# Kernel tuning notes

Measured on AMD Instinct MI355X. Metric: run time of the kernel, lower is better.

The kernel has to match this reference:

```python
import math
import jax
import jax.numpy as jnp
from jax import lax

D_MODEL = 1024
BATCH = 16
SEQ = 256
DEPTH = 4
DEC_BATCH = 4
DEC_SEQ = 2048
PAST_LEN = 256

GRID_W = 64
F32 = jnp.float32

MLA_HEADS = 8
QK_NOPE = 64
QK_ROPE = 32
QK_HEAD = QK_NOPE + QK_ROPE
V_HEAD = 64
Q_RANK = 256
KV_RANK = 128
ROPE_THETA = 10000.0
Q_BLOCK = 128

SSD_HEADS = 4
SSD_HEAD_DIM = 64
SSD_INNER = SSD_HEADS * SSD_HEAD_DIM
SSD_GROUPS = 2
SSD_STATE = 64
SSD_CONV = 5
SSD_CHUNK = 128

CM_CH = 256
CM_WIDTH = 31

D_FF = -(-8 * D_MODEL // (3 * 256)) * 256
N_MOD = 6

MLA_IN = Q_RANK + KV_RANK + QK_ROPE
SSD_XBC = SSD_INNER + 2 * SSD_GROUPS * SSD_STATE
SSD_IN = SSD_INNER + SSD_XBC + 2 * SSD_HEADS
CM_IN = 2 * CM_CH
OFF_SSD = MLA_IN
OFF_CM = MLA_IN + SSD_IN
IN_WIDTH = OFF_CM + CM_IN
MIX_WIDTH = MLA_HEADS * V_HEAD + SSD_INNER + CM_CH


def rmsnorm(x, g, eps=1e-6):
    xf = x.astype(F32)
    y = xf * lax.rsqrt(jnp.mean(xf * xf, axis=-1, keepdims=True) + eps)
    return (y * g.astype(F32)).astype(x.dtype)


def layernorm(x, g, b, eps=1e-5):
    xf = x.astype(F32)
    mu = jnp.mean(xf, axis=-1, keepdims=True)
    var = jnp.mean(jnp.square(xf - mu), axis=-1, keepdims=True)
    y = (xf - mu) * lax.rsqrt(var + eps)
    return (y * g.astype(F32) + b.astype(F32)).astype(x.dtype)


def dwconv(x, w, b):
    k = w.shape[0]
    y = lax.conv_general_dilated(x, w[:, None, :].astype(x.dtype), (1,), [(k // 2, k // 2)],
                                 dimension_numbers=('NWC', 'WIO', 'NWC'),
                                 feature_group_count=x.shape[-1])
    return y + b


def rope_tables(t):
    rows = t // GRID_W
    row = jnp.repeat(jnp.arange(rows), GRID_W).astype(F32)
    col = (jnp.arange(rows * GRID_W) % GRID_W).astype(F32)
    nf = QK_ROPE // 4
    inv = ROPE_THETA ** (-jnp.arange(nf, dtype=F32) / nf)
    ang = jnp.stack([row[:, None] * inv, col[:, None] * inv], axis=1)
    return jnp.cos(ang), jnp.sin(ang)


def apply_rope(x, cos, sin):
    xf = x.astype(F32).reshape(x.shape[:-1] + (2, 2, QK_ROPE // 4))
    x1, x2 = xf[..., 0, :], xf[..., 1, :]
    c, s = cos[:, None], sin[:, None]
    out = jnp.stack([x1 * c - x2 * s, x2 * c + x1 * s], axis=-2)
    return out.reshape(x.shape).astype(x.dtype)


def block_attention(q, k, v):
    b, tq, h, dk = q.shape
    nb = tq // Q_BLOCK
    scale = dk ** -0.5
    qb = q.reshape(b, nb, Q_BLOCK, h, dk).transpose(1, 0, 2, 3, 4)

    def one_block(qi):
        s = jnp.einsum('bqhd,bkhd->bhqk', qi, k).astype(F32) * scale
        p = jax.nn.softmax(s, axis=-1).astype(v.dtype)
        return jnp.einsum('bhqk,bkhd->bqhd', p, v)

    o = lax.map(one_block, qb)
    return o.transpose(1, 0, 2, 3, 4).reshape(b, tq, h, v.shape[-1])


def mla_kv(ckv, kr_h, w_ukv):
    b, t, _ = ckv.shape
    kv = (ckv @ w_ukv).reshape(b, t, MLA_HEADS, QK_NOPE + V_HEAD)
    k = jnp.concatenate([kv[..., :QK_NOPE],
                         jnp.broadcast_to(kr_h, (b, t, MLA_HEADS, QK_ROPE))], axis=-1)
    return k, kv[..., QK_NOPE:]


def mla_mixer(comb, lp, rope, ctx):
    b, t, _ = comb.shape
    q = rmsnorm(comb[..., :Q_RANK], lp['g_q']) @ lp['w_uq']
    q = q.reshape(b, t, MLA_HEADS, QK_HEAD)
    ckv = rmsnorm(comb[..., Q_RANK:Q_RANK + KV_RANK], lp['g_kv'])
    kr = comb[..., Q_RANK + KV_RANK:MLA_IN]
    q_nope, q_rope = q[..., :QK_NOPE], q[..., QK_NOPE:]
    kr_h = kr[:, :, None, :]
    if rope is not None:
        q_rope = apply_rope(q_rope, *rope)
        kr_h = apply_rope(kr_h, *rope)
    q = jnp.concatenate([q_nope, q_rope], axis=-1)
    k, v = mla_kv(ckv, kr_h, lp['w_ukv'])
    if ctx is not None:
        k_c, v_c = mla_kv(ctx[0], ctx[1][:, :, None, :], lp['w_ukv'])
        k = jnp.concatenate([k_c, k], axis=1)
        v = jnp.concatenate([v_c, v], axis=1)
    o = block_attention(q, k, v).reshape(b, t, MLA_HEADS * V_HEAD)
    return o, ckv, kr


def ssd_scan(x, dt, bm, cm, a, h0):
    bsz, t, h, p = x.shape
    n = bm.shape[-1]
    nc = t // SSD_CHUNK
    L = SSD_CHUNK
    xf = (x.astype(F32) * dt[..., None]).reshape(bsz, nc, L, h, p)
    bf = bm.astype(F32).reshape(bsz, nc, L, h, n)
    cf = cm.astype(F32).reshape(bsz, nc, L, h, n)
    acs = jnp.cumsum((dt * a).reshape(bsz, nc, L, h).transpose(0, 3, 1, 2), axis=-1)
    lower = jnp.tril(jnp.ones((L, L), bool))
    seg = jnp.exp(jnp.where(lower, acs[..., :, None] - acs[..., None, :], -jnp.inf))
    y_diag = jnp.einsum('bclhn,bcshn,bhcls,bcshp->bclhp', cf, bf, seg, xf)
    decay_to_end = jnp.exp(acs[..., -1:] - acs)
    chunk_states = jnp.einsum('bclhn,bhcl,bclhp->bchpn', bf, decay_to_end, xf)
    chunk_decay = jnp.exp(acs[..., -1])

    def step(hc, inp):
        s_c, d_c = inp
        return d_c[:, :, None, None] * hc + s_c, hc

    h_fin, h_in = lax.scan(step, h0.astype(F32),
                           (chunk_states.transpose(1, 0, 2, 3, 4), chunk_decay.transpose(2, 0, 1)))
    y_off = jnp.einsum('bclhn,cbhpn,bhcl->bclhp', cf, h_in, jnp.exp(acs))
    y = (y_diag + y_off).reshape(bsz, t, h, p)
    return y.astype(x.dtype), h_fin.astype(h0.dtype)


def ssd_mixer(comb, lp, h0):
    b, t, _ = comb.shape
    z = comb[..., :SSD_INNER]
    xbc = jax.nn.silu(dwconv(comb[..., SSD_INNER:SSD_INNER + SSD_XBC], lp['ssd_conv_w'], lp['ssd_conv_b']))
    xs = xbc[..., :SSD_INNER].reshape(b, t, SSD_HEADS, SSD_HEAD_DIM)
    gn = SSD_GROUPS * SSD_STATE
    rep = SSD_HEADS // SSD_GROUPS
    bm = jnp.repeat(xbc[..., SSD_INNER:SSD_INNER + gn].reshape(b, t, SSD_GROUPS, SSD_STATE), rep, axis=2)
    cm = jnp.repeat(xbc[..., SSD_INNER + gn:].reshape(b, t, SSD_GROUPS, SSD_STATE), rep, axis=2)
    dt_raw = comb[..., SSD_INNER + SSD_XBC:].reshape(b, t, 2, SSD_HEADS)
    y = jnp.zeros_like(xs)
    finals = []
    for d in range(2):
        dt = jax.nn.softplus(dt_raw[:, :, d].astype(F32) + lp['ssd_dt_bias'][d].astype(F32))
        a = -jnp.exp(lp['ssd_a_log'][d].astype(F32))
        args = (xs, dt, bm, cm)
        if d == 1:
            args = tuple(jnp.flip(u, axis=1) for u in args)
        yd, hd = ssd_scan(*args, a, h0[:, d])
        if d == 1:
            yd = jnp.flip(yd, axis=1)
        y = y + yd + lp['ssd_d'][d][:, None] * xs
        finals.append(hd)
    y = y.reshape(b, t, SSD_INNER)
    y = rmsnorm(y * jax.nn.silu(z), lp['ssd_norm_g'])
    return y, jnp.stack(finals, axis=1)


def conv_module(comb, lp):
    g = comb[..., :CM_CH] * jax.nn.sigmoid(comb[..., CM_CH:])
    g = dwconv(g, lp['cm_conv_w'], lp['cm_conv_b'])
    return jax.nn.silu(layernorm(g, lp['cm_ln_g'], lp['cm_ln_b']))


def layer(x, cond, lp, rope=None, ctx=None):
    mod = (jax.nn.silu(cond) @ lp['w_ada'] + lp['b_ada'])[:, None, :]
    sh1, sc1, g1, sh2, sc2, g2 = jnp.split(mod, N_MOD, axis=-1)
    h = rmsnorm(x, lp['g_mix']) * (1 + sc1) + sh1
    comb = h @ lp['w_in']
    attn, ckv, kr = mla_mixer(comb[..., :MLA_IN], lp, rope, None if ctx is None else ctx[:2])
    if ctx is None:
        h0 = jnp.zeros((x.shape[0], 2, SSD_HEADS, SSD_HEAD_DIM, SSD_STATE), x.dtype)
    else:
        h0 = ctx[2]
    ssm, h_fin = ssd_mixer(comb[..., OFF_SSD:OFF_CM], lp, h0)
    conv = conv_module(comb[..., OFF_CM:], lp)
    mixed = jnp.concatenate([attn, ssm, conv], axis=-1)
    x = x + g1 * (mixed @ lp['w_out'])
    h = rmsnorm(x, lp['g_ffn']) * (1 + sc2) + sh2
    ff = (jax.nn.silu(h @ lp['w_gate']) * (h @ lp['w_up'])) @ lp['w_down']
    x = x + g2 * ff
    return x, ckv, kr, h_fin


def setup_inputs(seed: int = 0) -> dict:
    key = jax.random.key(seed)
    ks = jax.random.split(key, 32)
    L = DEPTH

    def nrm(k, shape, s):
        return jax.random.normal(k, shape, F32) * s

    def gain(k, shape):
        return 1.0 + 0.02 * jax.random.normal(k, shape, F32)

    dt0 = jnp.exp(jax.random.uniform(ks[17], (L, 2, SSD_HEADS), F32,
                                     minval=math.log(1e-3), maxval=math.log(1e-1)))
    return dict(
        x_prompt=nrm(ks[0], (BATCH, SEQ, D_MODEL), 1.0),
        x_sample=nrm(ks[1], (DEC_BATCH, DEC_SEQ, D_MODEL), 1.0),
        c=nrm(ks[2], (DEC_BATCH, D_MODEL), 1.0),
        cache_ckv=nrm(ks[3], (DEC_BATCH, L, PAST_LEN, KV_RANK), 1.0),
        cache_krope=nrm(ks[4], (DEC_BATCH, L, PAST_LEN, QK_ROPE), 1.0),
        state_ssd=nrm(ks[5], (DEC_BATCH, L, 2, SSD_HEADS, SSD_HEAD_DIM, SSD_STATE), 0.5),
        c_ctx=nrm(ks[6], (D_MODEL,), 1.0),
        w_ada=nrm(ks[7], (L, D_MODEL, N_MOD * D_MODEL), 0.5 * D_MODEL ** -0.5),
        b_ada=nrm(ks[8], (L, N_MOD * D_MODEL), 0.02),
        g_mix=gain(ks[9], (L, D_MODEL)),
        w_in=nrm(ks[10], (L, D_MODEL, IN_WIDTH), D_MODEL ** -0.5),
        g_q=gain(ks[11], (L, Q_RANK)),
        w_uq=nrm(ks[12], (L, Q_RANK, MLA_HEADS * QK_HEAD), Q_RANK ** -0.5),
        g_kv=gain(ks[13], (L, KV_RANK)),
        w_ukv=nrm(ks[14], (L, KV_RANK, MLA_HEADS * (QK_NOPE + V_HEAD)), KV_RANK ** -0.5),
        ssd_conv_w=nrm(ks[15], (L, SSD_CONV, SSD_XBC), SSD_CONV ** -0.5),
        ssd_conv_b=nrm(ks[16], (L, SSD_XBC), 0.02),
        ssd_dt_bias=dt0 + jnp.log(-jnp.expm1(-dt0)),
        ssd_a_log=jnp.log(jax.random.uniform(ks[18], (L, 2, SSD_HEADS), F32, minval=1.0, maxval=16.0)),
        ssd_d=gain(ks[19], (L, 2, SSD_HEADS)),
        ssd_norm_g=gain(ks[20], (L, SSD_INNER)),
        cm_conv_w=nrm(ks[21], (L, CM_WIDTH, CM_CH), CM_WIDTH ** -0.5),
        cm_conv_b=nrm(ks[22], (L, CM_CH), 0.02),
        cm_ln_g=gain(ks[23], (L, CM_CH)),
        cm_ln_b=nrm(ks[24], (L, CM_CH), 0.02),
        w_out=nrm(ks[25], (L, MIX_WIDTH, D_MODEL), MIX_WIDTH ** -0.5),
        g_ffn=gain(ks[26], (L, D_MODEL)),
        w_gate=nrm(ks[27], (L, D_MODEL, D_FF), D_MODEL ** -0.5),
        w_up=nrm(ks[28], (L, D_MODEL, D_FF), D_MODEL ** -0.5),
        w_down=nrm(ks[29], (L, D_FF, D_MODEL), D_FF ** -0.5),
        g_final=gain(ks[30], (D_MODEL,)),
    )


def reference(x_prompt, x_sample, c, cache_ckv, cache_krope, state_ssd, c_ctx, w_ada, b_ada,
              g_mix, w_in, g_q, w_uq, g_kv, w_ukv, ssd_conv_w, ssd_conv_b, ssd_dt_bias,
              ssd_a_log, ssd_d, ssd_norm_g, cm_conv_w, cm_conv_b, cm_ln_g, cm_ln_b, w_out,
              g_ffn, w_gate, w_up, w_down, g_final):
    rope = rope_tables(x_sample.shape[1])
# ... rest of the reference not shown
```

## Files before the change

### kernel.hip

```cpp
#include <hip/hip_runtime.h>
#include <hip/hip_cooperative_groups.h>
#include <stdint.h>
#include <stdio.h>
namespace cg = cooperative_groups;

#ifndef USE_CG_SYNC
#define USE_CG_SYNC 0
#endif

#define DI __device__ __forceinline__
#define LAS __attribute__((address_space(3)))
typedef unsigned short u16;
typedef __bf16 bf2_t __attribute__((ext_vector_type(2)));
typedef float f2_t __attribute__((ext_vector_type(2)));
using bf16x8 = __attribute__((ext_vector_type(8))) short;
using s16x4 = __attribute__((ext_vector_type(4))) short;
using f32x4 = __attribute__((ext_vector_type(4))) float;
using u32x4 = __attribute__((ext_vector_type(4))) unsigned;
using u32x2 = __attribute__((ext_vector_type(2))) unsigned;

#define MFMA(a, b, c) __builtin_amdgcn_mfma_f32_16x16x32_bf16((a), (b), (c), 0, 0, 0)

constexpr int NTOK = 12288, NCTX = 4096, KVROWS = 13312;
constexpr int INW = 1704, INWP = 1792, DFF = 2816;
constexpr size_t O_CKV = 12582912, O_KR = 14680064, O_SSD = 15204352;
constexpr int LDS_MAIN = 131072;
constexpr int LDS_BYTES = LDS_MAIN + 64;
constexpr int NTHREADS = 512;

struct P {
  const float *x_prompt, *x_sample, *c, *cache_ckv, *cache_krope, *state_ssd, *c_ctx, *w_ada, *b_ada, *g_mix, *w_in,
      *g_q, *w_uq, *g_kv, *w_ukv, *ssd_conv_w, *ssd_conv_b, *ssd_dt_bias, *ssd_a_log, *ssd_d, *ssd_norm_g, *cm_conv_w,
      *cm_conv_b, *cm_ln_g, *cm_ln_b, *w_out, *g_ffn, *w_gate, *w_up, *w_down, *g_final;
  float* out;
  unsigned* bar;
  unsigned* ctr;
  u16 *wt_in, *wt_uq, *wt_ukv, *wt_out, *wt_gu, *wt_down;
  float *mod, *ropec, *ropes;
  u16* hb;
  u16* comb;
  u16* act;
  u16 *qn, *ckvn, *qbuf, *knope, *vt, *krope;
  float *xbc, *dtb, *ydir;
};

typedef const __attribute__((address_space(4))) P CP;
DI CP& get_params() {
  unsigned long long kp = (unsigned long long)__builtin_amdgcn_kernarg_segment_ptr();
  asm volatile("" : "+s"(kp));
  return *(CP*)kp;
}
DI int opaque_tid() { int t = threadIdx.x; asm volatile("" : "+v"(t)); return t; }

DI unsigned pack2(float a, float b) {
  f2_t v = {a, b};
  bf2_t r = __builtin_convertvector(v, bf2_t);
  return __builtin_bit_cast(unsigned, r);
}
DI u16 f2bf(float a) { return (u16)(pack2(a, 0.f) & 0xffffu); }
DI float bf2f(u16 v) { return __uint_as_float(((unsigned)v) << 16); }
DI float frcp(float x) { return __builtin_amdgcn_rcpf(x); }
DI float xrow16_max(float x) {
  auto s = __builtin_amdgcn_permlane16_swap(__float_as_uint(x), __float_as_uint(x), false, false);
  x = fmaxf(__uint_as_float(s[0]), __uint_as_float(s[1]));
  auto t = __builtin_amdgcn_permlane32_swap(__float_as_uint(x), __float_as_uint(x), false, false);
  return fmaxf(__uint_as_float(t[0]), __uint_as_float(t[1]));
}
DI float xrow16_sum(float x) {
  auto s = __builtin_amdgcn_permlane16_swap(__float_as_uint(x), __float_as_uint(x), false, false);
  x = __uint_as_float(s[0]) + __uint_as_float(s[1]);
  auto t = __builtin_amdgcn_permlane32_swap(__float_as_uint(x), __float_as_uint(x), false, false);
  return __uint_as_float(t[0]) + __uint_as_float(t[1]);
}
template <int CTRL> DI float dppf(float x) {
  return __builtin_bit_cast(float, __builtin_amdgcn_mov_dpp(__builtin_bit_cast(int, x), CTRL, 0xf, 0xf, true));
}
DI float wave_sum(float x) {
  x += dppf<0xB1>(x);
  x += dppf<0x4E>(x);
  x += dppf<0x141>(x);
  x += dppf<0x128>(x);
  return xrow16_sum(x);
}
DI float sigmoidf(float x) { return frcp(1.f + __expf(-x)); }
DI float siluf(float x) { return x * frcp(1.f + __expf(-x)); }

#define XB_TMO      128
#define XB_XCNT(j)  (256  + 64 * (j))
#define XB_XSUB(j)  (1280 + 64 * (j))
#define XB_XGEN(j)  (2304 + 64 * (j))
#define XB_TOP      3328
#define XB_TOPGEN   3392
#define XB_SPIN_CAP (1u << 20)
DI unsigned xb_ld(unsigned* p) { return __hip_atomic_load(p, __ATOMIC_RELAXED, __HIP_MEMORY_SCOPE_AGENT); }
DI unsigned xb_add(unsigned* p, unsigned v) { return __hip_atomic_fetch_add(p, v, __ATOMIC_RELAXED, __HIP_MEMORY_SCOPE_AGENT); }
DI unsigned xb_xcc_id() { return (unsigned)__builtin_amdgcn_s_getreg((3 << 11) | 20) & 0xFu; }
#define XB_SPIN(cond, bar) do { unsigned _sp = 0; while (cond) { __builtin_amdgcn_s_sleep(1); \
    if ((++_sp & 255u) == 0u) { if (xb_ld(&(bar)[XB_TMO])) break; if (_sp > XB_SPIN_CAP) { atomicAdd(&(bar)[XB_TMO], 1u); break; } } } } while (0)
struct XcdBarrier { unsigned* bar; unsigned x; volatile LAS unsigned* st; };
DI XcdBarrier xcd_barrier_post(unsigned* bar, volatile LAS unsigned* st) {
  XcdBarrier b; b.bar = bar; b.x = xb_xcc_id(); b.st = st;
  if (threadIdx.x == 0) (void)xb_add(&bar[XB_XCNT(b.x)], 1u);
  return b;
}
DI void xcd_barrier_complete(unsigned* bar, unsigned x, unsigned& nloc, unsigned& nx) {
  const unsigned G = gridDim.x * gridDim.y * gridDim.z;
  unsigned sum, cnt, mine, sp = 0u;
  for (;;) {
    sum = 0u; cnt = 0u; mine = 0u;
#pragma unroll
    for (unsigned j = 0; j < 16; ++j) { const unsigned c = xb_ld(&bar[XB_XCNT(j)]); sum += c; cnt += (c > 0u) ? 1u : 0u; mine = (j == x) ? c : mine; }
    if (sum == G) break;
    __builtin_amdgcn_s_sleep(1);
    if ((++sp & 255u) == 0u) { if (xb_ld(&bar[XB_TMO])) break; if (sp > XB_SPIN_CAP) { atomicAdd(&bar[XB_TMO], 1u); break; } }
  }
  nloc = mine > 0u ? mine : 1u; nx = cnt > 0u ? cnt : 1u;
}
DI void xcd_barrier(const XcdBarrier& b0) {
  asm volatile("s_waitcnt vmcnt(0)" ::: "memory");
  __syncthreads();
  if (threadIdx.x == 0) {
    XcdBarrier b; b.bar = get_params().bar; b.x = xb_xcc_id(); b.st = b0.st;
    unsigned* bar = b.bar;
    __builtin_amdgcn_s_waitcnt(0);
    unsigned nloc = b.st[0], nx = b.st[1];
    if (nloc == 0u) { xcd_barrier_complete(bar, b.x, nloc, nx); b.st[0] = nloc; b.st[1] = nx; }
    const unsigned old = xb_add(&bar[XB_XSUB(b.x)], 1u);
    const unsigned gen = old / nloc;
    if (old + 1u == (gen + 1u) * nloc) {
      __builtin_amdgcn_fence(__ATOMIC_RELEASE, "agent");
      asm volatile("s_waitcnt vmcnt(0)" ::: "memory");
      const unsigned og = xb_add(&bar[XB_TOP], 1u);
      const unsigned tg = og / nx;
      if (og + 1u == (tg + 1u) * nx) xb_add(&bar[XB_TOPGEN], 1u);
      else XB_SPIN(xb_ld(&bar[XB_TOPGEN]) == tg, bar);
      __builtin_amdgcn_fence(__ATOMIC_ACQUIRE, "agent");
      xb_add(&bar[XB_XGEN(b.x)], 1u);
      asm volatile("s_waitcnt vmcnt(0)" ::: "memory");
    } else {
      XB_SPIN(xb_ld(&bar[XB_XGEN(b.x)]) == gen, bar);
      __builtin_amdgcn_fence(__ATOMIC_ACQUIRE, "agent");
      asm volatile("s_waitcnt vmcnt(0)" ::: "memory");
    }
  }
  __syncthreads();
}

enum { E_COMB = 0, E_Q = 1, E_KV = 2, E_RES = 3, E_SWIGLU = 4 };

DI int lds_byte(int r, int c) {
  const int st = (r >> 4) * 2 + (c >> 5), ob = (r & 15) * 64 + (c & 31) * 2;
  return st * 1024 + (ob ^ (((ob >> 9) & 1) << 5));
}
DI void stage_rc(int b, int& R, int& C) {
  const int st = b >> 10, sb = b & 1023, swz = sb ^ (((sb >> 9) & 1) << 5);
  R = (st >> 1) * 16 + swz / 64;
  C = (st & 1) * 32 + (swz % 64) / 2;
}
DI void tile_rc(int t, int nM, int nN, int& pm, int& pn) {
  const int nwg = nM * nN;
  const int q = nwg / 8, r = nwg % 8, xcd = t % 8, off = t / 8;
  const int w = (xcd < r ? xcd * (q + 1) : r * (q + 1) + (xcd - r) * q) + off;
  const int nig = 8 * nN, gid = w / nig, fm = gid * 8;
  const int gsz = (nM - fm) < 8 ? (nM - fm) : 8;
  pm = fm + ((w % nig) % gsz);
  pn = (w % nig) / gsz;
}

DI u32x4 widen16(u32x2 a, u32x2 b) {
  auto s0 = __builtin_amdgcn_permlane16_swap(a[0], b[0], false, false);
  auto s1 = __builtin_amdgcn_permlane16_swap(a[1], b[1], false, false);
  u32x4 r = {s0[0], s1[0], s0[1], s1[1]};
  return r;
}

template <int EPI, int MT>
DI void gemm_epilogue(CP& p, int l, const f32x4 (&acc)[MT][4], int mb, int nb, int goff, int fr, int fq) {
  if (EPI == E_COMB || EPI == E_Q || EPI == E_SWIGLU) {
    const int tsel = fq & 1, csel = (fq >> 1) * 8;
// ... 433 lines not shown
      for (int j = 0; j < 5; ++j) {
        acc += w.cw[i][j] * cr[(j - 2) * PSTR + 672 + c];
      }
      p.xbc[(size_t)tok * 512 + c] = siluf(acc);
    }
  }
  if (lane < 8) {
    const float x = cr[1184 + lane] + w.dtb;
    const float sp = x > 20.f ? x : log1pf(expf(x));
    p.dtb[(size_t)tok * 8 + lane] = sp;
  }
}

DI void prep_tile(CP& p, int l, int ti, char* smem) {
  const int tid = opaque_tid(), wave = tid >> 6;
  int base, t0, T;
  if (ti < 256) { base = (ti >> 4) * 256; t0 = (ti & 15) * 16; T = 256; }
  else { const int j = ti - 256; base = NCTX + (j >> 7) * 2048; t0 = (j & 127) * 16; T = 2048; }
  LAS float* sr = (LAS float*)smem;
  const int lane = tid & 63;
  PrepW pw;
  prep_load_w(p, l, lane, pw);
  __syncthreads();
  u32x4 stg[6];
#pragma unroll
  for (int i = 0; i < 6; ++i) {
    const int idx = tid + i * 512;
    const int row = idx / 149, c8 = idx - row * 149;
    const int t = t0 - 2 + row;
    stg[i] = (u32x4){0u, 0u, 0u, 0u};
    if (idx < 2980 && t >= 0 && t < T) stg[i] = *(const u32x4*)(p.comb + (size_t)(base + t) * INW + c8 * 8);
  }
#pragma unroll
  for (int i = 0; i < 6; ++i) {
    const int idx = tid + i * 512;
    const int row = idx / 149, c8 = idx - row * 149;
    if (idx < 2980) {
      f32x4 lo, hi;
      lo[0] = __uint_as_float(stg[i][0] << 16); lo[1] = __uint_as_float(stg[i][0] & 0xffff0000u);
      lo[2] = __uint_as_float(stg[i][1] << 16); lo[3] = __uint_as_float(stg[i][1] & 0xffff0000u);
      hi[0] = __uint_as_float(stg[i][2] << 16); hi[1] = __uint_as_float(stg[i][2] & 0xffff0000u);
      hi[2] = __uint_as_float(stg[i][3] << 16); hi[3] = __uint_as_float(stg[i][3] & 0xffff0000u);
      *(LAS f32x4*)(sr + row * PSTR + c8 * 8) = lo;
      *(LAS f32x4*)(sr + row * PSTR + c8 * 8 + 4) = hi;
    }
  }
  __syncthreads();
#pragma unroll
  for (int i = 0; i < 2; ++i) {
    const int tt = wave * 2 + i;
    prep_row(p, l, base + t0 + tt, sr + (tt + 2) * PSTR, pw, lane);
  }
}

DI void cm_tile(CP& p, int l, int ti, char* smem) {
  const int tid = opaque_tid(), lane = tid & 63, wave = tid >> 6;
  int base, t0, T;
  if (ti < 128) { base = (ti >> 3) * 256; t0 = (ti & 7) * 32; T = 256; }
  else { const int j = ti - 128; base = NCTX + (j >> 6) * 2048; t0 = (j & 63) * 32; T = 2048; }
  LAS float* sg = (LAS float*)smem;
  LAS float* so = sg + 62 * 256;
  const int c = tid & 255, half = tid >> 8;
  float w[31];
#pragma unroll
  for (int j = 0; j < 31; ++j) w[j] = p.cm_conv_w[(size_t)(l * 31 + j) * 256 + c];
  const float bias = p.cm_conv_b[l * 256 + c];
  __syncthreads();
  {
    u32x4 ra[4], rb[4];
#pragma unroll
    for (int i = 0; i < 4; ++i) {
      const int idx = tid + i * 512;
      const int r = idx >> 5, c8 = idx & 31;
      const int t = t0 - 15 + r;
      ra[i] = (u32x4){0u, 0u, 0u, 0u}; rb[i] = (u32x4){0u, 0u, 0u, 0u};
      if (idx < 62 * 32 && t >= 0 && t < T) {
        const u16* cr = p.comb + (size_t)(base + t) * INW;
        ra[i] = *(const u32x4*)(cr + 1192 + c8 * 8);
        rb[i] = *(const u32x4*)(cr + 1448 + c8 * 8);
      }
    }
#pragma unroll
    for (int i = 0; i < 4; ++i) {
      const int idx = tid + i * 512;
      const int r = idx >> 5, c8 = idx & 31;
      if (idx < 62 * 32) {
        f32x4 lo, hi;
#pragma unroll
        for (int q = 0; q < 2; ++q) {
          lo[2 * q] = __uint_as_float(ra[i][q] << 16) * sigmoidf(__uint_as_float(rb[i][q] << 16));
          lo[2 * q + 1] = __uint_as_float(ra[i][q] & 0xffff0000u) * sigmoidf(__uint_as_float(rb[i][q] & 0xffff0000u));
          hi[2 * q] = __uint_as_float(ra[i][q + 2] << 16) * sigmoidf(__uint_as_float(rb[i][q + 2] << 16));
          hi[2 * q + 1] = __uint_as_float(ra[i][q + 2] & 0xffff0000u) * sigmoidf(__uint_as_float(rb[i][q + 2] & 0xffff0000u));
        }
        *(LAS f32x4*)(sg + r * 256 + c8 * 8) = lo;
        *(LAS f32x4*)(sg + r * 256 + c8 * 8 + 4) = hi;
      }
    }
  }
  __syncthreads();
#pragma unroll 1
  for (int t4 = 0; t4 < 4; ++t4) {
    const int tb = half * 16 + t4 * 4;
    float a0 = bias, a1 = bias, a2 = bias, a3 = bias;
#pragma unroll
    for (int j = 0; j < 34; ++j) {
      const float x = sg[(tb + j) * 256 + c];
      if (j < 31) a0 += w[j] * x;
      if (j >= 1 && j < 32) a1 += w[j - 1] * x;
      if (j >= 2 && j < 33) a2 += w[j - 2] * x;
      if (j >= 3) a3 += w[j - 3] * x;
    }
    so[tb * 256 + c] = a0;
    so[(tb + 1) * 256 + c] = a1;
    so[(tb + 2) * 256 + c] = a2;
    so[(tb + 3) * 256 + c] = a3;
  }
  __syncthreads();
  {
    float lg[4], lb[4];
#pragma unroll
    for (int i = 0; i < 4; ++i) { lg[i] = p.cm_ln_g[l * 256 + lane + 64 * i]; lb[i] = p.cm_ln_b[l * 256 + lane + 64 * i]; }
#pragma unroll
    for (int tt = 0; tt < 4; ++tt) {
      const int t = wave * 4 + tt;
      float v[4];
      float sm = 0.f;
#pragma unroll
      for (int i = 0; i < 4; ++i) { v[i] = so[t * 256 + lane + 64 * i]; sm += v[i]; }
      const float mean = wave_sum(sm) * (1.f / 256.f);
      float q = 0.f;
#pragma unroll
      for (int i = 0; i < 4; ++i) { const float d = v[i] - mean; q += d * d; }
      const float var = wave_sum(q) * (1.f / 256.f);
      const float rstd = rsqrtf(var + 1e-5f);
#pragma unroll
      for (int i = 0; i < 4; ++i) {
        const int cc = lane + 64 * i;
        float y = (v[i] - mean) * rstd * lg[i] + lb[i];
        y = siluf(y);
        p.hb[(size_t)(base + t0 + t) * 1024 + 768 + cc] = f2bf(y);
      }
    }
  }
}

DI void ssd_item(CP& p, int l, int seq, int h, int dir, char* smem) {
  const int tid = opaque_tid(), lane = tid & 63, wave = tid >> 6, lr = lane & 15, g = lane >> 4;
  const int rt = wave & 3, ch = wave >> 2;
  const bool lat = seq >= 16;
  const int b = lat ? seq - 16 : seq;
  const int T = lat ? 2048 : 256;
  const int qbase = lat ? NCTX + b * 2048 : b * 256;
  u16* sC = (u16*)smem;
  u16* sB = sC + 64 * 72;
  u16* sBt = sB + 64 * 72;
  u16* sXt = sBt + 64 * 72;
  u16* sXw = sXt + 64 * 72;
  u16* sM = sXw + 64 * 72;
  u16* sH = sM + 64 * 72;
  float* sdtA = (float*)(sH + 64 * 72);
  float* sacsA = sdtA + 2048;
  float* swA = sacsA + 2048;
  const float Aneg = -expf(p.ssd_a_log[(l * 2 + dir) * 4 + h]);
  const int grp = h >> 1;
  f32x4 hacc[2];
  if (lat) {
    const float* src = p.state_ssd + ((size_t)(((b * 4 + l) * 2 + dir) * 4 + h)) * 4096;
#pragma unroll
    for (int n2 = 0; n2 < 2; ++n2) hacc[n2] = *(const f32x4*)(src + (rt * 16 + lr) * 64 + (ch * 2 + n2) * 16 + g * 4);
  } else {
#pragma unroll
    for (int n2 = 0; n2 < 2; ++n2) hacc[n2] = (f32x4){0.f, 0.f, 0.f, 0.f};
  }
  __syncthreads();
#pragma unroll
  for (int n2 = 0; n2 < 2; ++n2) {
    u32x2 pk = {pack2(hacc[n2][0], hacc[n2][1]), pack2(hacc[n2][2], hacc[n2][3])};
    *(u32x2*)(sH + (rt * 16 + lr) * 72 + (ch * 2 + n2) * 16 + g * 4) = pk;
  }
  const int nch = T >> 6;
  {
    float dv[4];
#pragma unroll
    for (int i = 0; i < 4; ++i) {
      const int cq = wave + 8 * i;
      dv[i] = cq < nch ? p.dtb[(size_t)(qbase + cq * 64 + lane) * 8 + dir * 4 + h] : 0.f;
    }
#pragma unroll
    for (int i = 0; i < 4; ++i) {
      const int cq = wave + 8 * i;
      float sc = dv[i] * Aneg;
      if (!dir) {
#pragma unroll
        for (int o = 1; o < 64; o <<= 1) { const float tv = __shfl_up(sc, o); if (lane >= o) sc += tv; }
      } else {
#pragma unroll
        for (int o = 1; o < 64; o <<= 1) { const float tv = __shfl_down(sc, o); if (lane + o < 64) sc += tv; }
      }
      const float tot = __shfl(sc, dir ? 0 : 63);
      if (cq < nch) { sdtA[cq * 64 + lane] = dv[i]; sacsA[cq * 64 + lane] = sc; swA[cq * 64 + lane] = __expf(tot - sc) * dv[i]; }
    }
  }
  const int e = lane;
  const int r = tid >> 3, cc = (tid & 7) * 8;
  float xs[8], bs[8];
  f32x4 cv[2], bv[2];
  {
    const int c0 = dir ? nch - 1 : 0;
    const float* rowp = p.xbc + (size_t)(qbase + c0 * 64 + wave * 8) * 512;
#pragma unroll
    for (int i = 0; i < 8; ++i) {
      xs[i] = rowp[i * 512 + h * 64 + e];
      bs[i] = rowp[i * 512 + 256 + grp * 64 + e];
    }
    const float* rowq = p.xbc + (size_t)(qbase + c0 * 64 + r) * 512;
#pragma unroll
    for (int i = 0; i < 2; ++i) {
      bv[i] = *(const f32x4*)(rowq + 256 + grp * 64 + cc + i * 4);
      cv[i] = *(const f32x4*)(rowq + 384 + grp * 64 + cc + i * 4);
    }
  }
  __syncthreads();
#pragma unroll 1
  for (int ci = 0; ci < nch; ++ci) {
    const int c = dir ? nch - 1 - ci : ci;
    const int tok0 = qbase + c * 64;
    const float* sdt = sdtA + c * 64;
    const float* sacs = sacsA + c * 64;
    const float total = dir ? sacs[0] : sacs[63];
    {
      const f32x4 w0 = *(const f32x4*)(swA + c * 64 + wave * 8), w1 = *(const f32x4*)(swA + c * 64 + wave * 8 + 4);
      u32x4 c0 = {pack2(cv[0][0], cv[0][1]), pack2(cv[0][2], cv[0][3]), pack2(cv[1][0], cv[1][1]), pack2(cv[1][2], cv[1][3])};
      *(u32x4*)(sC + r * 72 + cc) = c0;
      u32x4 b0 = {pack2(bv[0][0], bv[0][1]), pack2(bv[0][2], bv[0][3]), pack2(bv[1][0], bv[1][1]), pack2(bv[1][2], bv[1][3])};
      *(u32x4*)(sB + r * 72 + cc) = b0;
      u32x4 tb = {pack2(bs[0], bs[1]), pack2(bs[2], bs[3]), pack2(bs[4], bs[5]), pack2(bs[6], bs[7])};
      u32x4 tx = {pack2(xs[0], xs[1]), pack2(xs[2], xs[3]), pack2(xs[4], xs[5]), pack2(xs[6], xs[7])};
      u32x4 tw = {pack2(xs[0] * w0[0], xs[1] * w0[1]), pack2(xs[2] * w0[2], xs[3] * w0[3]),
                  pack2(xs[4] * w1[0], xs[5] * w1[1]), pack2(xs[6] * w1[2], xs[7] * w1[3])};
      *(u32x4*)(sBt + e * 72 + wave * 8) = tb;
      *(u32x4*)(sXt + e * 72 + wave * 8) = tx;
      *(u32x4*)(sXw + e * 72 + wave * 8) = tw;
    }
    if (ci + 1 < nch) {
      const int cn = dir ? nch - 2 - ci : ci + 1;
      const float* rowp = p.xbc + (size_t)(qbase + cn * 64 + wave * 8) * 512;
#pragma unroll
      for (int i = 0; i < 8; ++i) {
        xs[i] = rowp[i * 512 + h * 64 + e];
        bs[i] = rowp[i * 512 + 256 + grp * 64 + e];
      }
      const float* rowq = p.xbc + (size_t)(qbase + cn * 64 + r) * 512;
#pragma unroll
      for (int i = 0; i < 2; ++i) {
        bv[i] = *(const f32x4*)(rowq + 256 + grp * 64 + cc + i * 4);
        cv[i] = *(const f32x4*)(rowq + 384 + grp * 64 + cc + i * 4);
      }
    }
    __syncthreads();
    f32x4 gacc[2];
#pragma unroll
    for (int s2 = 0; s2 < 2; ++s2) gacc[s2] = (f32x4){0.f, 0.f, 0.f, 0.f};
#pragma unroll
    for (int ks = 0; ks < 2; ++ks) {
      const bf16x8 cf = *(const bf16x8*)(sC + (rt * 16 + lr) * 72 + ks * 32 + g * 8);
#pragma unroll
      for (int s2 = 0; s2 < 2; ++s2) {
        const bf16x8 bfr = *(const bf16x8*)(sB + ((ch * 2 + s2) * 16 + lr) * 72 + ks * 32 + g * 8);
        gacc[s2] = MFMA(bfr, cf, gacc[s2]);
      }
    }
    int opq;
    asm volatile("v_mov_b32 %0, 0" : "=v"(opq));
    const int li = rt * 16 + lr + opq;
    const float acs_l = sacs[li];
#pragma unroll
    for (int s2 = 0; s2 < 2; ++s2) {
      const int sb0 = (ch * 2 + s2) * 16 + g * 4;
      const f32x4 acs_s = *(const f32x4*)(sacs + sb0);
      const f32x4 dt_s = *(const f32x4*)(sdt + sb0);
      float mv[4];
#pragma unroll
      for (int i = 0; i < 4; ++i) {
        const int si = sb0 + i;
        const bool ok = dir ? (si >= li) : (si <= li);
        mv[i] = ok ? gacc[s2][i] * __expf(acs_l - acs_s[i]) * dt_s[i] : 0.f;
      }
      u32x2 pk = {pack2(mv[0], mv[1]), pack2(mv[2], mv[3])};
      *(u32x2*)(sM + li * 72 + sb0) = pk;
    }
    __syncthreads();
    f32x4 yd[2], yo[2];
#pragma unroll
    for (int p2 = 0; p2 < 2; ++p2) { yd[p2] = (f32x4){0.f, 0.f, 0.f, 0.f}; yo[p2] = (f32x4){0.f, 0.f, 0.f, 0.f}; }
#pragma unroll
    for (int ks = 0; ks < 2; ++ks) {
      const bf16x8 mf = *(const bf16x8*)(sM + (rt * 16 + lr) * 72 + ks * 32 + g * 8);
      const bf16x8 cf = *(const bf16x8*)(sC + (rt * 16 + lr) * 72 + ks * 32 + g * 8);
#pragma unroll
      for (int p2 = 0; p2 < 2; ++p2) {
        const bf16x8 xf = *(const bf16x8*)(sXt + ((ch * 2 + p2) * 16 + lr) * 72 + ks * 32 + g * 8);
        const bf16x8 hf = *(const bf16x8*)(sH + ((ch * 2 + p2) * 16 + lr) * 72 + ks * 32 + g * 8);
        yd[p2] = MFMA(xf, mf, yd[p2]);
        yo[p2] = MFMA(hf, cf, yo[p2]);
      }
    }
    {
      const float e = __expf(acs_l);
      float* yrow = p.ydir + ((size_t)dir * NTOK + tok0 + rt * 16 + lr) * 256 + h * 64 + ch * 32 + g * 4;
#pragma unroll
      for (int p2 = 0; p2 < 2; ++p2) {
        f32x4 yv;
#pragma unroll
        for (int i = 0; i < 4; ++i) yv[i] = yd[p2][i] + e * yo[p2][i];
        *(f32x4*)(yrow + p2 * 16) = yv;
      }
    }
    f32x4 hn[2];
#pragma unroll
    for (int n2 = 0; n2 < 2; ++n2) hn[n2] = (f32x4){0.f, 0.f, 0.f, 0.f};
#pragma unroll
    for (int ks = 0; ks < 2; ++ks) {
      const bf16x8 xw = *(const bf16x8*)(sXw + (rt * 16 + lr) * 72 + ks * 32 + g * 8);
#pragma unroll
      for (int n2 = 0; n2 < 2; ++n2) {
        const bf16x8 bt = *(const bf16x8*)(sBt + ((ch * 2 + n2) * 16 + lr) * 72 + ks * 32 + g * 8);
        hn[n2] = MFMA(bt, xw, hn[n2]);
      }
    }
    const float et = __expf(total);
#pragma unroll
    for (int n2 = 0; n2 < 2; ++n2) hacc[n2] = hacc[n2] * et + hn[n2];
    __syncthreads();
#pragma unroll
    for (int n2 = 0; n2 < 2; ++n2) {
      u32x2 pk = {pack2(hacc[n2][0], hacc[n2][1]), pack2(hacc[n2][2], hacc[n2][3])};
      *(u32x2*)(sH + (rt * 16 + lr) * 72 + (ch * 2 + n2) * 16 + g * 4) = pk;
    }
  }
  if (!lat) {
    float* dst = p.out + O_SSD + ((size_t)(((b * 4 + l) * 2 + dir) * 4 + h)) * 4096;
#pragma unroll
    for (int n2 = 0; n2 < 2; ++n2) *(f32x4*)(dst + (rt * 16 + lr) * 64 + (ch * 2 + n2) * 16 + g * 4) = hacc[n2];
  }
}

DI void ssd_final_rows4(CP& p, int l, int tok0) {
  const int lane = opaque_tid() & 63;
  const int c = lane * 4, h = c >> 6;
  const float dd = p.ssd_d[(l * 2 + 0) * 4 + h] + p.ssd_d[(l * 2 + 1) * 4 + h];
  const f32x4 gg = *(const f32x4*)(p.ssd_norm_g + l * 256 + c);
  f32x4 y0[4], y1[4], xs[4];
  u32x2 zr[4];
#pragma unroll
  for (int a = 0; a < 4; ++a) {
    const int tok = tok0 + a;
    y0[a] = *(const f32x4*)(p.ydir + (size_t)tok * 256 + c);
    y1[a] = *(const f32x4*)(p.ydir + ((size_t)NTOK + tok) * 256 + c);
    xs[a] = *(const f32x4*)(p.xbc + (size_t)tok * 512 + c);
    zr[a] = *(const u32x2*)(p.comb + (size_t)tok * INW + 416 + c);
  }
#pragma unroll
  for (int a = 0; a < 4; ++a) {
    const int tok = tok0 + a;
    const f32x4 z = {__uint_as_float(zr[a][0] << 16), __uint_as_float(zr[a][0] & 0xffff0000u), __uint_as_float(zr[a][1] << 16),
                     __uint_as_float(zr[a][1] & 0xffff0000u)};
    f32x4 v;
    float ss = 0.f;
#pragma unroll
    for (int j = 0; j < 4; ++j) {
      v[j] = (y0[a][j] + y1[a][j] + dd * xs[a][j]) * siluf(z[j]);
      ss += v[j] * v[j];
    }
    ss = wave_sum(ss);
    const float rstd = rsqrtf(ss * (1.f / 256.f) + 1e-6f);
    u32x2 pk = {pack2(v[0] * rstd * gg[0], v[1] * rstd * gg[1]), pack2(v[2] * rstd * gg[2], v[3] * rstd * gg[3])};
    *(u32x2*)(p.hb + (size_t)tok * 1024 + 512 + c) = pk;
  }
}

DI void attn_item(CP& p, int seq, int h, int qb, char* smem) {
  const int tid = opaque_tid(), lane = tid & 63, wave = tid >> 6, lr = lane & 15, g = lane >> 4;
  const bool lat = seq >= 16;
  int Tk, kvbase, qtok0;
  if (!lat) { Tk = 256; kvbase = seq * 256; qtok0 = seq * 256; }
  else { const int b = seq - 16; Tk = 2304; kvbase = NCTX + b * 2304; qtok0 = NCTX + b * 2048 + qb * 256; }
  LAS u16* sKb = (LAS u16*)smem;
  LAS u16* sVb = sKb + 256 * 104;
  bf16x8 qf[2][3];
#pragma unroll
  for (int qt = 0; qt < 2; ++qt) {
    const int tok = qtok0 + wave * 32 + qt * 16 + lr;
#pragma unroll
    for (int ks = 0; ks < 3; ++ks) qf[qt][ks] = *(const bf16x8*)(p.qbuf + (size_t)tok * 768 + h * 96 + ks * 32 + g * 8);
    if (lat) {
      const int t = (tok - NCTX) & 2047;
      const int axis = g >> 1, half = g & 1;
      const float* cs = p.ropec + t * 16 + axis * 8;
      const float* sn = p.ropes + t * 16 + axis * 8;
      bf16x8 r;
#pragma unroll
      for (int j = 0; j < 8; ++j) {
        const float x = bf2f((u16)qf[qt][2][j]);
        const float pr = __shfl_xor(x, 16);
        const float c = cs[j], s = sn[j];
        const float o = half ? x * c + pr * s : x * c - pr * s;
        r[j] = (short)f2bf(o);
      }
      qf[qt][2] = r;
    }
  }
  f32x4 o[2][4];
#pragma unroll
  for (int qt = 0; qt < 2; ++qt)
#pragma unroll
    for (int dt = 0; dt < 4; ++dt) o[qt][dt] = (f32x4){0.f, 0.f, 0.f, 0.f};
  float mrow[2] = {-1e30f, -1e30f}, lrow[2] = {0.f, 0.f};
  const float cs2 = 0.10206207261596574f * 1.4426950408889634f;
  const int nst = Tk >> 8;
  const u16* gk = p.knope + (size_t)(kvbase + (tid >> 3)) * 512 + h * 64 + (tid & 7) * 8;
  const u16* gr = p.krope + (size_t)(kvbase + (tid >> 2)) * 32 + (tid & 3) * 8;
  const u16* gv = p.vt + (size_t)512 * kvbase + (size_t)(h * 64 + (tid >> 5)) * Tk + (tid & 31) * 8;
  u32x4 rk[4], rr[2], rv[4];
#pragma unroll
  for (int i = 0; i < 4; ++i) { rk[i] = *(const u32x4*)(gk + (size_t)i * 64 * 512); rv[i] = *(const u32x4*)(gv + (size_t)i * 16 * Tk); }
#pragma unroll
  for (int i = 0; i < 2; ++i) rr[i] = *(const u32x4*)(gr + (size_t)i * 128 * 32);
#pragma unroll 1
  for (int st = 0; st < nst; ++st) {
    __syncthreads();
#pragma unroll
    for (int i = 0; i < 4; ++i) {
      *(LAS u32x4*)(sKb + ((tid >> 3) + i * 64) * 104 + (tid & 7) * 8) = rk[i];
      *(LAS u32x4*)(sVb + ((tid >> 5) + i * 16) * 264 + (tid & 31) * 8) = rv[i];
    }
#pragma unroll
    for (int i = 0; i < 2; ++i) *(LAS u32x4*)(sKb + ((tid >> 2) + i * 128) * 104 + 64 + (tid & 3) * 8) = rr[i];
    __syncthreads();
    if (st + 1 < nst) {
      const size_t ko = (size_t)(st + 1) * 256;
#pragma unroll
      for (int i = 0; i < 4; ++i) { rk[i] = *(const u32x4*)(gk + (ko + i * 64) * 512); rv[i] = *(const u32x4*)(gv + (size_t)i * 16 * Tk + ko); }
// ... 229 lines not shown
```

Baseline: 2.506 ms.

## Double-buffer SSD chunk tiles in LDS to drop a barrier per chunk

The SSD scan now keeps two sets of the C/B/Bt/Xt/Xw bf16 tiles in shared memory. The next chunk's tiles are written into the spare set while the current chunk's mask matrix is being built, and global loads are issued two chunks ahead. This removes one __syncthreads per chunk and overlaps tile staging with compute. In exchange, LDS use per block grows to about 136 KB and register pressure rises from holding prefetched values longer.

Measured after the change: 2.461 ms. About the same (-1.8%).

```diff
diff --git a/kernel.hip b/kernel.hip
--- a/kernel.hip
+++ b/kernel.hip
@@ -24,7 +24,7 @@
 constexpr int NTOK = 12288, NCTX = 4096, KVROWS = 13312;
 constexpr int INW = 1704, INWP = 1792, DFF = 2816;
 constexpr size_t O_CKV = 12582912, O_KR = 14680064, O_SSD = 15204352;
-constexpr int LDS_MAIN = 131072;
+constexpr int LDS_MAIN = 139264;
 constexpr int LDS_BYTES = LDS_MAIN + 64;
 constexpr int NTHREADS = 512;
 
@@ -764,13 +764,10 @@
   const int b = lat ? seq - 16 : seq;
   const int T = lat ? 2048 : 256;
   const int qbase = lat ? NCTX + b * 2048 : b * 256;
-  u16* sC = (u16*)smem;
-  u16* sB = sC + 64 * 72;
-  u16* sBt = sB + 64 * 72;
-  u16* sXt = sBt + 64 * 72;
-  u16* sXw = sXt + 64 * 72;
-  u16* sM = sXw + 64 * 72;
-  u16* sH = sM + 64 * 72;
+  constexpr int TSZ = 64 * 72;
+  u16* tset = (u16*)smem;
+  u16* sM = tset + 2 * 5 * TSZ;
+  u16* sH = sM + TSZ;
   float* sdtA = (float*)(sH + 64 * 72);
   float* sacsA = sdtA + 2048;
   float* swA = sacsA + 2048;
@@ -834,6 +831,39 @@
     }
   }
   __syncthreads();
+#define SSD_WRITE_TILES(SET, CH) do {                                                                                    \
+    u16* wC_ = tset + (SET) * 5 * TSZ; u16* wB_ = wC_ + TSZ; u16* wBt_ = wB_ + TSZ; u16* wXt_ = wBt_ + TSZ; u16* wXw_ = wXt_ + TSZ; \
+    const f32x4 w0 = *(const f32x4*)(swA + (CH) * 64 + wave * 8), w1 = *(const f32x4*)(swA + (CH) * 64 + wave * 8 + 4);   \
+    u32x4 c0 = {pack2(cv[0][0], cv[0][1]), pack2(cv[0][2], cv[0][3]), pack2(cv[1][0], cv[1][1]), pack2(cv[1][2], cv[1][3])}; \
+    *(u32x4*)(wC_ + r * 72 + cc) = c0;                                                                                    \
+    u32x4 b0 = {pack2(bv[0][0], bv[0][1]), pack2(bv[0][2], bv[0][3]), pack2(bv[1][0], bv[1][1]), pack2(bv[1][2], bv[1][3])}; \
+    *(u32x4*)(wB_ + r * 72 + cc) = b0;                                                                                    \
+    u32x4 tb = {pack2(bs[0], bs[1]), pack2(bs[2], bs[3]), pack2(bs[4], bs[5]), pack2(bs[6], bs[7])};                       \
+    u32x4 tx = {pack2(xs[0], xs[1]), pack2(xs[2], xs[3]), pack2(xs[4], xs[5]), pack2(xs[6], xs[7])};                       \
+    u32x4 tw = {pack2(xs[0] * w0[0], xs[1] * w0[1]), pack2(xs[2] * w0[2], xs[3] * w0[3]),                                  \
+                pack2(xs[4] * w1[0], xs[5] * w1[1]), pack2(xs[6] * w1[2], xs[7] * w1[3])};                                 \
+    *(u32x4*)(wBt_ + e * 72 + wave * 8) = tb;                                                                             \
+    *(u32x4*)(wXt_ + e * 72 + wave * 8) = tx;                                                                             \
+    *(u32x4*)(wXw_ + e * 72 + wave * 8) = tw;                                                                             \
+  } while (0)
+#define SSD_PREFETCH(CH) do {                                                                                            \
+    const float* rowp = p.xbc + (size_t)(qbase + (CH) * 64 + wave * 8) * 512;                                             \
+    _Pragma("unroll") for (int i = 0; i < 8; ++i) {                                                                       \
+      xs[i] = rowp[i * 512 + h * 64 + e];                                                                                 \
+      bs[i] = rowp[i * 512 + 256 + grp * 64 + e];                                                                         \
+    }                                                                                                                     \
+    const float* rowq = p.xbc + (size_t)(qbase + (CH) * 64 + r) * 512;                                                    \
+    _Pragma("unroll") for (int i = 0; i < 2; ++i) {                                                                       \
+      bv[i] = *(const f32x4*)(rowq + 256 + grp * 64 + cc + i * 4);                                                        \
+      cv[i] = *(const f32x4*)(rowq + 384 + grp * 64 + cc + i * 4);                                                        \
+    }                                                                                                                     \
+  } while (0)
+  {
+    const int c0 = dir ? nch - 1 : 0;
+    SSD_WRITE_TILES(0, c0);
+    if (nch > 1) { const int c1 = dir ? nch - 2 : 1; SSD_PREFETCH(c1); }
+  }
+  __syncthreads();
 #pragma unroll 1
   for (int ci = 0; ci < nch; ++ci) {
     const int c = dir ? nch - 1 - ci : ci;
@@ -841,36 +871,8 @@
     const float* sdt = sdtA + c * 64;
     const float* sacs = sacsA + c * 64;
     const float total = dir ? sacs[0] : sacs[63];
-    {
-      const f32x4 w0 = *(const f32x4*)(swA + c * 64 + wave * 8), w1 = *(const f32x4*)(swA + c * 64 + wave * 8 + 4);
-      u32x4 c0 = {pack2(cv[0][0], cv[0][1]), pack2(cv[0][2], cv[0][3]), pack2(cv[1][0], cv[1][1]), pack2(cv[1][2], cv[1][3])};
-      *(u32x4*)(sC + r * 72 + cc) = c0;
-      u32x4 b0 = {pack2(bv[0][0], bv[0][1]), pack2(bv[0][2], bv[0][3]), pack2(bv[1][0], bv[1][1]), pack2(bv[1][2], bv[1][3])};
-      *(u32x4*)(sB + r * 72 + cc) = b0;
-      u32x4 tb = {pack2(bs[0], bs[1]), pack2(bs[2], bs[3]), pack2(bs[4], bs[5]), pack2(bs[6], bs[7])};
-      u32x4 tx = {pack2(xs[0], xs[1]), pack2(xs[2], xs[3]), pack2(xs[4], xs[5]), pack2(xs[6], xs[7])};
-      u32x4 tw = {pack2(xs[0] * w0[0], xs[1] * w0[1]), pack2(xs[2] * w0[2], xs[3] * w0[3]),
-                  pack2(xs[4] * w1[0], xs[5] * w1[1]), pack2(xs[6] * w1[2], xs[7] * w1[3])};
-      *(u32x4*)(sBt + e * 72 + wave * 8) = tb;
-      *(u32x4*)(sXt + e * 72 + wave * 8) = tx;
-      *(u32x4*)(sXw + e * 72 + wave * 8) = tw;
-    }
-    if (ci + 1 < nch) {
-      const int cn = dir ? nch - 2 - ci : ci + 1;
-      const float* rowp = p.xbc + (size_t)(qbase + cn * 64 + wave * 8) * 512;
-#pragma unroll
-      for (int i = 0; i < 8; ++i) {
-        xs[i] = rowp[i * 512 + h * 64 + e];
-        bs[i] = rowp[i * 512 + 256 + grp * 64 + e];
-      }
-      const float* rowq = p.xbc + (size_t)(qbase + cn * 64 + r) * 512;
-#pragma unroll
-      for (int i = 0; i < 2; ++i) {
-        bv[i] = *(const f32x4*)(rowq + 256 + grp * 64 + cc + i * 4);
-        cv[i] = *(const f32x4*)(rowq + 384 + grp * 64 + cc + i * 4);
-      }
-    }
-    __syncthreads();
+    const int cur = ci & 1;
+    u16* sC = tset + cur * 5 * TSZ; u16* sB = sC + TSZ; u16* sBt = sB + TSZ; u16* sXt = sBt + TSZ; u16* sXw = sXt + TSZ;
     f32x4 gacc[2];
 #pragma unroll
     for (int s2 = 0; s2 < 2; ++s2) gacc[s2] = (f32x4){0.f, 0.f, 0.f, 0.f};
@@ -901,6 +903,11 @@
       }
       u32x2 pk = {pack2(mv[0], mv[1]), pack2(mv[2], mv[3])};
       *(u32x2*)(sM + li * 72 + sb0) = pk;
+    }
+    if (ci + 1 < nch) {
+      const int cn = dir ? nch - 2 - ci : ci + 1;
+      SSD_WRITE_TILES(cur ^ 1, cn);
+      if (ci + 2 < nch) { const int c2 = dir ? nch - 3 - ci : ci + 2; SSD_PREFETCH(c2); }
     }
     __syncthreads();
     f32x4 yd[2], yo[2];
```
